# Performance work log

Hardware: AMD Instinct MI355X
Metric: run time of the kernel (lower is better)

## Reference

```python
"""Hybrid decoder trunk: DEPTH layers, each one pre-RMSNorm parallel-head-group mixer sub-layer.

Inputs:  x (BATCH, SEQ, D_MODEL) f32, mem (BATCH, N_MEM, D_MODEL) f32, positions (BATCH, SEQ) int32,
         per-layer parameters stacked on a leading DEPTH axis.
Output:  (BATCH, SEQ, D_MODEL) residual stream after DEPTH layers.

Per layer: h = RMSNorm(x); one combined input projection of h whose columns are partitioned into
  [attn q | attn k | attn v | attn gate | ssm u | ssm gate | xattn q | xattn gate];
  group A: causal sliding-window GQA (window 128) with QK-norm, rotary and learned per-head sinks,
           evaluated on banded 128-blocks (each query block sees its own and the previous key block);
  group B: S5-style complex-diagonal SSM, 16-channel groups each driving a 64-dim complex state
           (ZOH discretisation, associative scan), y = Re(C h) + D u, GELU, GLU;
  group C: 4-head cross-attention into the memory tokens (QK-norm, position free);
  each group output * SiLU(its gate); concatenation over groups -> one output projection -> residual add.
"""
import math
import jax, jax.numpy as jnp
from jax import lax
import numpy as np

D_MODEL = 1024
BATCH = 8
SEQ = 4096
DEPTH = 4

EPS = 1e-6
ROPE_THETA = 10000.0
NEG_INF = -1e30
HEAD_DIM = 64
N_Q_HEADS = 8
N_KV_HEADS = 2
GQA_GROUP = N_Q_HEADS // N_KV_HEADS
WINDOW = 128
BLOCK = 128
ATTN_WIDTH = N_Q_HEADS * HEAD_DIM
KV_WIDTH = N_KV_HEADS * HEAD_DIM
SSM_CH = 16
SSM_GROUPS = 32
SSM_STATE = 64
SSM_WIDTH = SSM_GROUPS * SSM_CH
N_MEM = 256
X_HEADS = 4
X_HEAD_DIM = 128
X_WIDTH = X_HEADS * X_HEAD_DIM

MIX_WIDTH = ATTN_WIDTH + SSM_WIDTH + X_WIDTH
SPLIT_SIZES = (ATTN_WIDTH, KV_WIDTH, KV_WIDTH, ATTN_WIDTH, SSM_WIDTH, SSM_WIDTH, X_WIDTH, X_WIDTH)
IN_WIDTH = sum(SPLIT_SIZES)
SPLIT_POINTS = tuple(int(v) for v in np.cumsum(SPLIT_SIZES)[:-1])


def _rms(x, g):
    xf = x.astype(jnp.float32)
    y = xf * lax.rsqrt(jnp.mean(xf * xf, axis=-1, keepdims=True) + EPS)
    return (y * g.astype(jnp.float32)).astype(x.dtype)


def _rope(x, pos):
    half = x.shape[-1] // 2
    inv = ROPE_THETA ** (-jnp.arange(half, dtype=jnp.float32) / half)
    ang = pos.astype(jnp.float32)[..., None] * inv
    cos = jnp.cos(ang)[:, :, None, :]
    sin = jnp.sin(ang)[:, :, None, :]
    xf = x.astype(jnp.float32)
    x1, x2 = xf[..., :half], xf[..., half:]
    out = jnp.concatenate([x1 * cos - x2 * sin, x2 * cos + x1 * sin], axis=-1)
    return out.astype(x.dtype)


def _sliding_window_attn(q, k, v, sinks):
    b, s = q.shape[0], q.shape[1]
    nb = s // BLOCK
    qb = q.reshape(b, nb, BLOCK, N_KV_HEADS, GQA_GROUP, HEAD_DIM)
    kb = k.reshape(b, nb, BLOCK, N_KV_HEADS, HEAD_DIM)
    vb = v.reshape(b, nb, BLOCK, N_KV_HEADS, HEAD_DIM)
    zk = jnp.zeros_like(kb[:, :1])
    kk = jnp.concatenate([jnp.concatenate([zk, kb[:, :-1]], axis=1), kb], axis=2)
    vv = jnp.concatenate([jnp.concatenate([zk, vb[:, :-1]], axis=1), vb], axis=2)
    scale = 1.0 / math.sqrt(HEAD_DIM)
    sc = jnp.einsum('bnqhgd,bnkhd->bnhgqk', qb, kk).astype(jnp.float32) * scale
    i = jnp.arange(BLOCK)[:, None]
    j = jnp.arange(2 * BLOCK)[None, :]
    band = (j >= i + BLOCK - WINDOW + 1) & (j <= i + BLOCK)
    first = (jnp.arange(nb) > 0)[:, None, None] | (j >= BLOCK)[None]
    valid = band[None] & first
    sc = jnp.where(valid[None, :, None, None], sc, NEG_INF)
    sink = sinks.astype(jnp.float32).reshape(N_KV_HEADS, GQA_GROUP)[None, None, :, :, None, None]
    m = jnp.maximum(jnp.max(sc, axis=-1, keepdims=True), sink)
    p = jnp.exp(sc - m)
    p = p / (jnp.sum(p, axis=-1, keepdims=True) + jnp.exp(sink - m))
    o = jnp.einsum('bnhgqk,bnkhd->bnqhgd', p.astype(v.dtype), vv)
    return o.reshape(b, s, ATTN_WIDTH)


def _ssm_scan_combine(e1, e2):
    a1r, a1i, b1r, b1i = e1
    a2r, a2i, b2r, b2i = e2
    return (a1r * a2r - a1i * a2i,
            a1r * a2i + a1i * a2r,
            a2r * b1r - a2i * b1i + b2r,
            a2r * b1i + a2i * b1r + b2i)


def _s5(u, lam_re, lam_im, log_dt, b_re, b_im, c_re, c_im, d_skip, w_glu, b_glu):
    b, s = u.shape[0], u.shape[1]
    f32 = jnp.float32
    uf = u.astype(f32).reshape(b, s, SSM_GROUPS, SSM_CH)
    lr, li = lam_re.astype(f32), lam_im.astype(f32)
    dt = jnp.exp(log_dt.astype(f32))[:, None]
    mag = jnp.exp(lr * dt)
    ar, ai = mag * jnp.cos(li * dt), mag * jnp.sin(li * dt)
    den = lr * lr + li * li
    fr = ((ar - 1.0) * lr + ai * li) / den
    fi = (ai * lr - (ar - 1.0) * li) / den
    br, bi = b_re.astype(f32), b_im.astype(f32)
    bbr = fr[..., None] * br - fi[..., None] * bi
    bbi = fr[..., None] * bi + fi[..., None] * br
    xr = jnp.einsum('bsgc,gpc->bsgp', uf, bbr)
    xi = jnp.einsum('bsgc,gpc->bsgp', uf, bbi)
    a_r = jnp.broadcast_to(ar[None, None], (1, s, SSM_GROUPS, SSM_STATE))
    a_i = jnp.broadcast_to(ai[None, None], (1, s, SSM_GROUPS, SSM_STATE))
    _, _, hr, hi = lax.associative_scan(_ssm_scan_combine, (a_r, a_i, xr, xi), axis=1)
    y = (jnp.einsum('bsgp,gcp->bsgc', hr, c_re.astype(f32))
         - jnp.einsum('bsgp,gcp->bsgc', hi, c_im.astype(f32)))
    y = (y + d_skip.astype(f32).reshape(SSM_GROUPS, SSM_CH) * uf).reshape(b, s, SSM_WIDTH)
    y = jax.nn.gelu(y)
    y = y * jax.nn.sigmoid(y @ w_glu.astype(f32) + b_glu.astype(f32))
    return y.astype(u.dtype)


def _mem_cross_attn(q, k, v):
    b, s = q.shape[0], q.shape[1]
    sc = jnp.einsum('bshd,bmhd->bhsm', q, k).astype(jnp.float32) / math.sqrt(X_HEAD_DIM)
    p = jax.nn.softmax(sc, axis=-1)
    o = jnp.einsum('bhsm,bmhd->bshd', p.astype(v.dtype), v)
    return o.reshape(b, s, X_WIDTH)


def setup_inputs(seed: int = 0) -> dict:
    key = jax.random.key(seed)
    ks = jax.random.split(key, 24)
    f32 = jnp.float32
    nrm = lambda k, shape, std: jax.random.normal(k, shape, f32) * std
    x = nrm(ks[0], (BATCH, SEQ, D_MODEL), 1.0)
    mem = nrm(ks[1], (BATCH, N_MEM, D_MODEL), 1.0)
    offset = jax.random.randint(ks[2], (BATCH, 1), 0, 4096, dtype=jnp.int32)
    positions = offset + jnp.arange(SEQ, dtype=jnp.int32)[None, :]
    norm_g = 1.0 + nrm(ks[3], (DEPTH, D_MODEL), 0.02)
    w_in = nrm(ks[4], (DEPTH, D_MODEL, IN_WIDTH), D_MODEL ** -0.5)
    q_norm_g = 1.0 + nrm(ks[5], (DEPTH, HEAD_DIM), 0.02)
    k_norm_g = 1.0 + nrm(ks[6], (DEPTH, HEAD_DIM), 0.02)
    sinks = nrm(ks[7], (DEPTH, N_Q_HEADS), 0.5)
    lam_re = -0.5 + nrm(ks[8], (DEPTH, SSM_GROUPS, SSM_STATE), 0.01)
    lam_im = (math.pi * jnp.arange(SSM_STATE, dtype=f32))[None, None, :] + nrm(ks[9], (DEPTH, SSM_GROUPS, SSM_STATE), 0.01)
    log_dt = jax.random.uniform(ks[10], (DEPTH, SSM_GROUPS), f32, math.log(1e-3), math.log(1e-1))
    b_re = nrm(ks[11], (DEPTH, SSM_GROUPS, SSM_STATE, SSM_CH), (2.0 * SSM_CH) ** -0.5)
    b_im = nrm(ks[12], (DEPTH, SSM_GROUPS, SSM_STATE, SSM_CH), (2.0 * SSM_CH) ** -0.5)
    c_re = nrm(ks[13], (DEPTH, SSM_GROUPS, SSM_CH, SSM_STATE), (2.0 * SSM_STATE) ** -0.5)
    c_im = nrm(ks[14], (DEPTH, SSM_GROUPS, SSM_CH, SSM_STATE), (2.0 * SSM_STATE) ** -0.5)
    d_skip = nrm(ks[15], (DEPTH, SSM_WIDTH), 1.0)
    w_glu = nrm(ks[16], (DEPTH, SSM_WIDTH, SSM_WIDTH), SSM_WIDTH ** -0.5)
    b_glu = nrm(ks[17], (DEPTH, SSM_WIDTH), 0.02)
    mem_norm_g = 1.0 + nrm(ks[18], (DEPTH, D_MODEL), 0.02)
    w_mem_kv = nrm(ks[19], (DEPTH, D_MODEL, 2 * X_WIDTH), D_MODEL ** -0.5)
    xq_norm_g = 1.0 + nrm(ks[20], (DEPTH, X_HEAD_DIM), 0.02)
    xk_norm_g = 1.0 + nrm(ks[21], (DEPTH, X_HEAD_DIM), 0.02)
    w_out = nrm(ks[22], (DEPTH, MIX_WIDTH, D_MODEL), (MIX_WIDTH * 2.0 * DEPTH) ** -0.5)
    return {"x": x, "mem": mem, "positions": positions, "norm_g": norm_g, "w_in": w_in,
            "q_norm_g": q_norm_g, "k_norm_g": k_norm_g, "sinks": sinks,
            "lam_re": lam_re, "lam_im": lam_im, "log_dt": log_dt,
            "b_re": b_re, "b_im": b_im, "c_re": c_re, "c_im": c_im, "d_skip": d_skip,
            "w_glu": w_glu, "b_glu": b_glu, "mem_norm_g": mem_norm_g, "w_mem_kv": w_mem_kv,
            "xq_norm_g": xq_norm_g, "xk_norm_g": xk_norm_g, "w_out": w_out}


def reference(x, mem, positions, norm_g, w_in, q_norm_g, k_norm_g, sinks, lam_re, lam_im, log_dt,
              b_re, b_im, c_re, c_im, d_skip, w_glu, b_glu, mem_norm_g, w_mem_kv,
              xq_norm_g, xk_norm_g, w_out):
    b, s = x.shape[0], x.shape[1]
    for l in range(DEPTH):
        h = _rms(x, norm_g[l])
        z = h @ w_in[l]
        aq, ak, av, ag, su, sg, xq, xg = jnp.split(z, SPLIT_POINTS, axis=-1)
        aq = _rope(_rms(aq.reshape(b, s, N_Q_HEADS, HEAD_DIM), q_norm_g[l]), positions)
        ak = _rope(_rms(ak.reshape(b, s, N_KV_HEADS, HEAD_DIM), k_norm_g[l]), positions)
        av = av.reshape(b, s, N_KV_HEADS, HEAD_DIM)
        out_a = _sliding_window_attn(aq, ak, av, sinks[l]) * jax.nn.silu(ag)
        out_b = _s5(su, lam_re[l], lam_im[l], log_dt[l], b_re[l], b_im[l], c_re[l], c_im[l],
                    d_skip[l], w_glu[l], b_glu[l]) * jax.nn.silu(sg)
        mkv = _rms(mem, mem_norm_g[l]) @ w_mem_kv[l]
        mk, mv = jnp.split(mkv, 2, axis=-1)
        mk = _rms(mk.reshape(b, N_MEM, X_HEADS, X_HEAD_DIM), xk_norm_g[l])
        mv = mv.reshape(b, N_MEM, X_HEADS, X_HEAD_DIM)
        xq = _rms(xq.reshape(b, s, X_HEADS, X_HEAD_DIM), xq_norm_g[l])
        out_c = _mem_cross_attn(xq, mk, mv) * jax.nn.silu(xg)
        y = jnp.concatenate([out_a, out_b, out_c], axis=-1) @ w_out[l]
        x = x + y.astype(x.dtype)
    return x
```

## Files before the change

### kernel.hip

```cpp
#include <hip/hip_runtime.h>
#include <cstdio>
#include <stdint.h>
#include <math.h>

constexpr int D_MODEL = 1024, BATCH = 8, SEQ = 4096, DEPTH = 4, MTOK = BATCH * SEQ;
constexpr int HD = 64, NQH = 8, NKVH = 2, WINDOW = 128;
constexpr int SSM_CH = 16, SSM_G = 32, SSM_P = 64, SSM_W = 512, N_MEM = 256, XH = 4, XHD = 128;
constexpr int MIX_W = 1536, IN_W = 3328;
constexpr int ZQ = 0, ZK = 512, ZV = 640, ZG = 768, ZU = 1280, ZSG = 1792, ZXQ = 2304, ZXG = 2816;
constexpr float EPS = 1e-6f;

typedef unsigned short bf16_t;
__device__ __forceinline__ bf16_t f2bf(float f) { _Float16 h = (_Float16)f; return __builtin_bit_cast(unsigned short, h); }
__device__ __forceinline__ float bf2f(bf16_t h) { return (float)__builtin_bit_cast(_Float16, h); }
__device__ __forceinline__ float sigmoidf_(float x) { return __builtin_amdgcn_rcpf(1.f + __expf(-x)); }
__device__ __forceinline__ float siluf_(float x) { return x * sigmoidf_(x); }
__device__ __forceinline__ float gelu_tanh(float x) { const float c = 0.7978845608028654f; float u = c * (x + 0.044715f * x * x * x); return 0.5f * x * (1.f + tanhf(u)); }
__device__ __forceinline__ float wave_sum(float v) {
#pragma unroll
    for (int o = 1; o < 64; o <<= 1) v += __shfl_xor(v, o);
    return v;
}

constexpr size_t MiB = 1u << 20;
// ... 53 lines not shown
struct SkipOrder : StaticOrder {
    int skip;
    __host__ __device__ void init2(int M, int N, int G_, int c_, int skip_) { init(M, N - BM, G_, c_); skip = skip_; }
    __host__ __device__ bool next(int i, Unit& u) const { if (!StaticOrder::next(i, u)) return false; if (u.pn >= skip) { u.pn += 1; u.c0 = u.pn * BM; } return true; }
};
struct DeferOrder {
    int nM, pn, G, c;
    __host__ __device__ void init(int M, int G_, int c_, int pn_) { nM = M / BM; G = G_; c = c_; pn = pn_; }
    __host__ __device__ bool next(int i, Unit& u) const { const int L = i * G + c; if (L >= nM) return false; u.pm = L; u.pn = pn; u.c0 = pn * BM; u.half = 0; u.idx = i; return true; }
    __device__ __forceinline__ void a_ready(const Unit&) const {}
    __device__ __forceinline__ void done(const Unit&) const {}
};
struct MemTailOrder {
    int k, stride, nM, nwg;
    __host__ __device__ void init(int M, int N, int G, int c, int first) { nM = M / BM; nwg = nM * (N / BM); k = c - first; stride = G - first; }
    __host__ __device__ bool next(int i, Unit& u) const {
        if (k < 0) return false;
        const int L = i * stride + k; if (L >= nwg) return false;
        u.pm = L % nM; u.pn = L / nM; u.c0 = u.pn * BM; u.half = 0; u.idx = i; return true;
    }
    __device__ __forceinline__ void a_ready(const Unit&) const {}
    __device__ __forceinline__ void done(const Unit&) const {}
};
__device__ __forceinline__ unsigned pk_f16(float lo, float hi) { f16x2 v = {(_Float16)lo, (_Float16)hi}; return __builtin_bit_cast(unsigned, v); }
__device__ __forceinline__ float h_lo(unsigned w) { return (float)__builtin_bit_cast(_Float16, (unsigned short)(w & 0xffffu)); }
__device__ __forceinline__ float h_hi(unsigned w) { return (float)__builtin_bit_cast(_Float16, (unsigned short)(w >> 16)); }

struct EpiZ {
    static constexpr bool PERM = true, AFTER_DRAIN = false;
    bf16_t* Z; const PG8_LAS float* rstd_lds; const bf16_t* rope; const float* qg; const float* kg;
    __device__ __forceinline__ void operator()(const f32x4 (&acc)[2][2][4][2], const Unit& u, int wr, int wc, int fr, int fq) const {
        const int row0 = u.pm * BM + wr * 64 + fr, cw = u.c0 + wc * 64, col0 = cw + 8 * fq;
        const bool is_q = cw < ZK, is_k = (cw >= ZK) && (cw < ZV), is_gate = (cw >= ZG && cw < ZU) || (cw >= ZSG && cw < ZXQ) || (cw >= ZXG);
        f32x4 g0a = {1.f, 1.f, 1.f, 1.f}, g0b = g0a, g1a = g0a, g1b = g0a; float qs = 1.f;
        if (is_q || is_k) { const float* g = is_q ? qg : kg; g0a = *(const f32x4*)(g + 8 * fq); g0b = *(const f32x4*)(g + 8 * fq + 4); g1a = *(const f32x4*)(g + 32 + 8 * fq); g1b = *(const f32x4*)(g + 36 + 8 * fq);
            if (is_q) qs = 0.125f * 1.4426950408889634f; }
#pragma unroll
        for (int ai = 0; ai < 2; ++ai)
#pragma unroll
            for (int m = 0; m < 4; ++m) { const int r = row0 + ai * HALF + m * 16;
                const float rs = rstd_lds[u.idx * 256 + wr * 64 + ai * HALF + m * 16 + fr];
                f32x4 a0 = acc[ai][0][m][0] * rs, a1 = acc[ai][0][m][1] * rs, b0 = acc[ai][1][m][0] * rs, b1 = acc[ai][1][m][1] * rs;
                if (is_q || is_k) {
                    float hs = ((a0[0] * a0[0] + a0[1] * a0[1]) + (a0[2] * a0[2] + a0[3] * a0[3])) + ((a1[0] * a1[0] + a1[1] * a1[1]) + (a1[2] * a1[2] + a1[3] * a1[3]))
                             + ((b0[0] * b0[0] + b0[1] * b0[1]) + (b0[2] * b0[2] + b0[3] * b0[3])) + ((b1[0] * b1[0] + b1[1] * b1[1]) + (b1[2] * b1[2] + b1[3] * b1[3]));
                    hs += __shfl_xor(hs, 16); hs += __shfl_xor(hs, 32);
// ... 5 lines not shown
                    const f32x4 ra0 = (a0 * c0 - b0 * n0) * qs, ra1 = (a1 * c1 - b1 * n1) * qs, rb0 = (b0 * c0 + a0 * n0) * qs, rb1 = (b1 * c1 + a1 * n1) * qs;
                    a0 = ra0; a1 = ra1; b0 = rb0; b1 = rb1;
                } else if (is_gate) {
#pragma unroll
                    for (int j = 0; j < 4; ++j) { a0[j] = a0[j] * sigmoidf_(a0[j]); a1[j] = a1[j] * sigmoidf_(a1[j]); b0[j] = b0[j] * sigmoidf_(b0[j]); b1[j] = b1[j] * sigmoidf_(b1[j]); }
                }
                bf16_t* rowp = Z + (size_t)r * IN_W + col0;
                u32x4 w; w.x = pk_f16(a0[0], a0[1]); w.y = pk_f16(a0[2], a0[3]); w.z = pk_f16(a1[0], a1[1]); w.w = pk_f16(a1[2], a1[3]); *(u32x4*)(rowp) = w;
                w.x = pk_f16(b0[0], b0[1]); w.y = pk_f16(b0[2], b0[3]); w.z = pk_f16(b1[0], b1[1]); w.w = pk_f16(b1[2], b1[3]); *(u32x4*)(rowp + 32) = w; }
    }
};
struct EpiGlu {
    static constexpr bool PERM = true, AFTER_DRAIN = false;
    const bf16_t* Y2; const bf16_t* Z; const float* bg; bf16_t* MIX;
    __device__ __forceinline__ void operator()(const f32x4 (&acc)[2][2][4][2], const Unit& u, int wr, int wc, int fr, int fq) const {
        const int row0 = u.pm * BM + wr * 64 + fr, col0 = u.c0 + wc * 64 + 8 * fq;
#pragma unroll
        for (int bj = 0; bj < 2; ++bj) { const int c = col0 + bj * 32;
            const f32x4 b0 = *(const f32x4*)(bg + c), b1 = *(const f32x4*)(bg + c + 4);
#pragma unroll
            for (int ai = 0; ai < 2; ++ai)
#pragma unroll
                for (int m = 0; m < 4; ++m) { const int r = row0 + ai * HALF + m * 16;
                    const u32x4 yv = *(const u32x4*)(Y2 + (size_t)r * SSM_W + c), sv = *(const u32x4*)(Z + (size_t)r * IN_W + ZSG + c);
                    const f32x4 a0 = acc[ai][bj][m][0] + b0, a1 = acc[ai][bj][m][1] + b1;
                    float o[8];
#pragma unroll
                    for (int j = 0; j < 4; ++j) { const unsigned yw = yv[j], sw = sv[j];
                        const float g0 = (j < 2) ? a0[2 * j] : a1[2 * j - 4], g1 = (j < 2) ? a0[2 * j + 1] : a1[2 * j - 3];
                        o[2 * j] = h_lo(yw) * sigmoidf_(g0) * h_lo(sw); o[2 * j + 1] = h_hi(yw) * sigmoidf_(g1) * h_hi(sw); }
                    u32x4 w; w.x = pk_f16(o[0], o[1]); w.y = pk_f16(o[2], o[3]); w.z = pk_f16(o[4], o[5]); w.w = pk_f16(o[6], o[7]);
                    *(u32x4*)(MIX + (size_t)r * MIX_W + 512 + c) = w; } }
    }
};
template <int MODE> struct EpiOut {
    static constexpr bool PERM = true, AFTER_DRAIN = false;
    const float* xin; float* xout; bf16_t* XB; float* sumsq;
    __device__ __forceinline__ void operator()(const f32x4 (&acc)[2][2][4][2], const Unit& u, int wr, int wc, int fr, int fq) const {
        const int row0 = u.pm * BM + wr * 64 + fr, col0 = u.c0 + wc * 64 + 8 * fq;
#pragma unroll
        for (int ai = 0; ai < 2; ++ai)
#pragma unroll
            for (int m = 0; m < 4; ++m) { const int r = row0 + ai * HALF + m * 16; const size_t off = (size_t)r * D_MODEL + col0; float ss = 0.f;
#pragma unroll
                for (int bj = 0; bj < 2; ++bj) { f32x4 x0, x1;
                    if (MODE == 0) { x0 = *(const f32x4*)(xin + off + bj * 32); x1 = *(const f32x4*)(xin + off + bj * 32 + 4); }
                    else { const u32x4 xv = *(const u32x4*)(XB + off + bj * 32); x0 = (f32x4){h_lo(xv.x), h_hi(xv.x), h_lo(xv.y), h_hi(xv.y)}; x1 = (f32x4){h_lo(xv.z), h_hi(xv.z), h_lo(xv.w), h_hi(xv.w)}; }
// ... 1 lines not shown
                    if (MODE == 2) { *(f32x4*)(xout + off + bj * 32) = o0; *(f32x4*)(xout + off + bj * 32 + 4) = o1; }
                    else { u32x4 w; w.x = pk_f16(o0[0], o0[1]); w.y = pk_f16(o0[2], o0[3]); w.z = pk_f16(o1[0], o1[1]); w.w = pk_f16(o1[2], o1[3]); *(u32x4*)(XB + off + bj * 32) = w;
                        ss += ((o0[0] * o0[0] + o0[1] * o0[1]) + (o0[2] * o0[2] + o0[3] * o0[3])) + ((o1[0] * o1[0] + o1[1] * o1[1]) + (o1[2] * o1[2] + o1[3] * o1[3])); } }
                if (MODE != 2) { ss += __shfl_xor(ss, 16); ss += __shfl_xor(ss, 32);
                    if (fq == 0) sumsq[(size_t)r * 16 + (u.c0 >> 8) * 4 + wc] = ss; } }
    }
};
struct EpiMemF32 {
    static constexpr bool PERM = false, AFTER_DRAIN = false;
    float* C; int ldc; const float* rstd;
    __device__ __forceinline__ void operator()(const f32x4 (&acc)[2][2][4][2], const Unit& u, int wr, int wc, int fr, int fq) const {
        const int row0 = u.pm * BM + wr * 64 + fr, col0 = u.c0 + wc * 32 + 4 * fq;
#pragma unroll
        for (int ai = 0; ai < 2; ++ai)
#pragma unroll
            for (int m = 0; m < 4; ++m) { const int r = row0 + ai * HALF + m * 16; const float rs = rstd[r]; float* rowp = C + (size_t)r * ldc + col0;
#pragma unroll
                for (int bj = 0; bj < 2; ++bj)
#pragma unroll
                    for (int n = 0; n < 2; ++n) *(f32x4*)(rowp + bj * HALF + n * 16) = acc[ai][bj][m][n] * rs; }
    }
};

template <class Epi, class Sched, bool ALIGN_EPI>
__device__ __forceinline__ void gemm_phase(PG8_LAS unsigned char* lds, const Gemm g, const Sched& S, const Epi& E) {
    int tid = threadIdx.x; asm volatile("" : "+v"(tid)); const int wid = __builtin_amdgcn_readfirstlane(tid >> 6), lane = tid & 63, wr = wid >> 2, wc = wid & 3, fr = lane & 15, fq = lane >> 4;
    const int K = g.K, nt = K / BK;
    unsigned voffA[2], voffB[2];
#pragma unroll
    for (int i = 0; i < 2; ++i) { int R, C; stage_rc(tid * 16 + i * 8192, R, C); const int Rb = Epi::PERM ? (64 * (R >> 5) + perm32(R & 31)) : R;
        voffA[i] = (unsigned)(R * K + C) * 2u; voffB[i] = (unsigned)(Rb * K + C) * 2u; }
    const size_t kstep = (size_t)(BK * 2);
    const size_t hstep = (size_t)HALF * K * 2;
    const size_t tstep = 2 * hstep;
    const size_t bhs = Epi::PERM ? (size_t)32 * K * 2 : hstep;
    const unsigned ldsw = (unsigned)wid * 1024u;
    const int aoff = lds_byte(wr * 64 + fr, fq * 8), boff = lds_byte(wc * 32 + fr, fq * 8);
#define PG8_SA(b, h) (((b) * 2 + (h)) * HTB)
#define PG8_SB(b, h) ((4 + (b) * 2 + (h)) * HTB)
#define PG8_STAGE(bufoff, gbase, voff) do { _Pragma("unroll") for (int _i = 0; _i < 2; ++_i) \
        __builtin_amdgcn_global_load_lds((const unsigned*)((const char*)(gbase) + (voff)[_i]), (PG8_LAS unsigned*)(lds + (bufoff) + ldsw + _i * 8192), 16, 0, 0); } while (0)
#define PG8_LDA(dst, b, h) do { _Pragma("unroll") for (int m = 0; m < 4; ++m) _Pragma("unroll") for (int k = 0; k < 2; ++k) dst[m][k] = *(const PG8_LAS f16x8*)(lds + PG8_SA(b, h) + aoff + m * 2048 + k * 1024); } while (0)
#define PG8_LDB(dst, b, h) do { _Pragma("unroll") for (int n = 0; n < 2; ++n) _Pragma("unroll") for (int k = 0; k < 2; ++k) dst[n][k] = *(const PG8_LAS f16x8*)(lds + PG8_SB(b, h) + boff + n * 2048 + k * 1024); } while (0)
#define PG8_MMA(ai, bj, At, Bt) do { __builtin_amdgcn_s_setprio(1); _Pragma("unroll") for (int m = 0; m < 4; ++m) _Pragma("unroll") for (int n = 0; n < 2; ++n) _Pragma("unroll") for (int k = 0; k < 2; ++k) \
        acc[ai][bj][m][n] = __builtin_amdgcn_mfma_f32_16x16x32_f16(Bt[n][k], At[m][k], acc[ai][bj][m][n], 0, 0, 0); __builtin_amdgcn_s_setprio(0); } while (0)
#define PG8_WAIT_V(n) asm volatile("s_waitcnt vmcnt(" #n ")" ::: "memory")
#define PG8_WAIT_L(n) asm volatile("s_waitcnt lgkmcnt(" #n ")" ::: "memory")
#define PG8_BAR __builtin_amdgcn_s_barrier()
#define PG8_SCHED __builtin_amdgcn_sched_barrier(0)
    Unit cur, nxt; int ui = 0;
    if (!S.next(0, cur)) return;
    f32x4 acc[2][2][4][2];
#pragma unroll
    for (int a = 0; a < 2; ++a)
#pragma unroll
        for (int b = 0; b < 2; ++b)
#pragma unroll
            for (int m = 0; m < 4; ++m)
#pragma unroll
                for (int n = 0; n < 2; ++n) acc[a][b][m][n] = (f32x4){0.f, 0.f, 0.f, 0.f};
    f16x8 At[4][2], B0[2][2], B1[2][2];
    const char* cA = (const char*)g.A + (size_t)cur.pm * tstep; const char* cB = (const char*)g.Bt + (size_t)cur.c0 * K * 2;
    S.a_ready(cur);
    PG8_STAGE(PG8_SB(0, 0), cB, voffB); PG8_STAGE(PG8_SB(0, 1), cB + bhs, voffB); PG8_STAGE(PG8_SA(0, 0), cA, voffA); PG8_STAGE(PG8_SA(0, 1), cA + hstep, voffA);
    if (wr == 1) PG8_BAR;
    PG8_WAIT_V(2); PG8_BAR;
    PG8_STAGE(PG8_SB(1, 0), cB + kstep, voffB); PG8_STAGE(PG8_SA(1, 0), cA + kstep, voffA); PG8_STAGE(PG8_SB(1, 1), cB + bhs + kstep, voffB);
    PG8_WAIT_V(6); PG8_BAR;
    for (;;) {
        const bool has_next = S.next(ui + 1, nxt);
        const char* nA = has_next ? (const char*)g.A + (size_t)nxt.pm * tstep : cA; const char* nB = has_next ? (const char*)g.Bt + (size_t)nxt.c0 * K * 2 : cB;
        for (int t = 0; t < nt; t += 2) {
            const bool last = (t == nt - 2);
            const char* a1 = cA + (size_t)(t + 1) * kstep;
            const char* a2 = last ? nA : cA + (size_t)(t + 2) * kstep; const char* b2 = last ? nB : cB + (size_t)(t + 2) * kstep;
            const char* a3 = a2 + kstep; const char* b3 = b2 + kstep;
            if (last && has_next) S.a_ready(nxt);
            PG8_LDB(B0, 0, 0); PG8_LDB(B1, 0, 1); PG8_SCHED; PG8_LDA(At, 0, 0); PG8_STAGE(PG8_SA(1, 1), a1 + hstep, voffA);
            PG8_WAIT_V(8); PG8_WAIT_L(0); PG8_BAR; PG8_MMA(0, 0, At, B0); if (!cur.half) PG8_MMA(0, 1, At, B1); PG8_BAR; PG8_SCHED;
            PG8_LDA(At, 0, 1); PG8_STAGE(PG8_SB(0, 0), b2, voffB); PG8_STAGE(PG8_SB(0, 1), b2 + bhs, voffB); PG8_STAGE(PG8_SA(0, 0), a2, voffA);
            PG8_WAIT_V(8); PG8_WAIT_L(0); PG8_BAR; PG8_MMA(1, 0, At, B0); if (!cur.half) PG8_MMA(1, 1, At, B1); PG8_BAR; PG8_SCHED;
            PG8_LDB(B0, 1, 0); PG8_LDB(B1, 1, 1); PG8_SCHED; PG8_LDA(At, 1, 0); PG8_STAGE(PG8_SA(0, 1), a2 + hstep, voffA);
            PG8_WAIT_V(8); PG8_WAIT_L(0); PG8_BAR; PG8_MMA(0, 0, At, B0); if (!cur.half) PG8_MMA(0, 1, At, B1); PG8_BAR; PG8_SCHED;
            PG8_LDA(At, 1, 1); PG8_STAGE(PG8_SB(1, 0), b3, voffB); PG8_STAGE(PG8_SB(1, 1), b3 + bhs, voffB); PG8_STAGE(PG8_SA(1, 0), a3, voffA);
            PG8_WAIT_V(8); PG8_WAIT_L(0); PG8_BAR; PG8_MMA(1, 0, At, B0); if (!cur.half) PG8_MMA(1, 1, At, B1); PG8_BAR; PG8_SCHED;
        }
        if constexpr (ALIGN_EPI) { if (wr == 0) PG8_BAR; }
        E(acc, cur, wr, wc, fr, fq); S.done(cur);
        if (!has_next) break;
#pragma unroll
        for (int a = 0; a < 2; ++a)
#pragma unroll
            for (int b = 0; b < 2; ++b)
#pragma unroll
                for (int m = 0; m < 4; ++m)
#pragma unroll
                    for (int n = 0; n < 2; ++n) acc[a][b][m][n] = (f32x4){0.f, 0.f, 0.f, 0.f};
        cur = nxt; cA = nA; cB = nB; ++ui;
        if constexpr (ALIGN_EPI) { if (wr == 1) PG8_BAR; }
    }
    PG8_WAIT_V(0);
    if constexpr (!ALIGN_EPI) { if (wr == 0) PG8_BAR; }
    PG8_BAR;
#undef PG8_SA
#undef PG8_SB
#undef PG8_STAGE
#undef PG8_LDA
#undef PG8_LDB
#undef PG8_MMA
#undef PG8_WAIT_V
#undef PG8_WAIT_L
#undef PG8_BAR
#undef PG8_SCHED
}
}

constexpr int NWAVES = 8, NTHREADS = 512;
constexpr int LDS_BYTES = 155648;
constexpr int LDSCTL_OFF = 154624;
#define LAS __attribute__((address_space(3)))
typedef unsigned v4u __attribute__((ext_vector_type(4)));
typedef float f32x4 __attribute__((ext_vector_type(4)));

struct Params {
    const float* x; const float* mem; const int* pos; const float* norm_g; const float* w_in; const float* q_norm_g; const float* k_norm_g; const float* sinks;
    const float* lam_re; const float* lam_im; const float* log_dt; const float* b_re; const float* b_im; const float* c_re; const float* c_im; const float* d_skip;
    const float* w_glu; const float* b_glu; const float* mem_norm_g; const float* w_mem_kv; const float* xq_norm_g; const float* xk_norm_g; const float* w_out;
    float* out; unsigned char* ws;
};

__device__ __forceinline__ void p0_transpose_item(const float* W, int K, int N, const float* scale, bf16_t* WT, LAS float* scr, int item, int lane) {
    const int nblk = N / 64, kb = item / nblk, nb = item % nblk, k0 = 64 * kb, n0 = 64 * nb;
    const int lr = lane >> 4, lc = (lane & 15) * 4;
#pragma unroll 4
    for (int i = 0; i < 16; ++i) { const int kk = 4 * i + lr; const float sc = scale ? scale[k0 + kk] : 1.f; const f32x4 v = *(const f32x4*)(W + (size_t)(k0 + kk) * N + n0 + lc);
        LAS float* d = scr + kk * 65 + lc; d[0] = v[0] * sc; d[1] = v[1] * sc; d[2] = v[2] * sc; d[3] = v[3] * sc; }
    asm volatile("s_waitcnt lgkmcnt(0)" ::: "memory");
    const int c = lane & 7;
#pragma unroll
    for (int j = 0; j < 8; ++j) { const int n = (lane >> 3) + 8 * j; const LAS float* s = scr + (8 * c) * 65 + n;
        v4u o; o.x = pg8::pk_f16(s[0 * 65], s[1 * 65]); o.y = pg8::pk_f16(s[2 * 65], s[3 * 65]); o.z = pg8::pk_f16(s[4 * 65], s[5 * 65]); o.w = pg8::pk_f16(s[6 * 65], s[7 * 65]);
        *(v4u*)(WT + (size_t)(n0 + n) * K + k0 + 8 * c) = o; }
// ... 192 lines not shown
            f32x16 p[4];
#pragma unroll
            for (int t = 0; t < 4; ++t) { const int kt = 4 * hf2 + t; f32x16 acc = {};
#pragma unroll
                for (int d0 = 0; d0 < 8; ++d0) acc = __builtin_amdgcn_mfma_f32_32x32x16_f16(*(const LAS f16x8*)(lds + ((kt * 8 + d0) * 64 + lane) * 16), qf[d0], acc, 0, 0, 0);
                p[t] = acc; asm volatile("" ::: "memory"); }
            float mx = -INFINITY;
#pragma unroll
            for (int t = 0; t < 4; ++t)
#pragma unroll
                for (int r = 0; r < 16; ++r) mx = fmaxf(mx, p[t][r]);
            mx = fmaxf(mx, __shfl_xor(mx, 32));
            float l = 0.f;
#pragma unroll
            for (int t = 0; t < 4; ++t) { const f32x16 dv = p[t] - mx;
#pragma unroll
                for (int r = 0; r < 16; ++r) p[t][r] = __builtin_amdgcn_exp2f(dv[r]);
                pa[hf2][t][0] = pack8(p[t], 0); pa[hf2][t][1] = pack8(p[t], 1); l = sum8_f16(pa[hf2][t][0], l); l = sum8_f16(pa[hf2][t][1], l); }
            l += __shfl_xor(l, 32);
            mh[hf2] = mx; lh[hf2] = l;
        }
        const float mm = fmaxf(mh[0], mh[1]); const float e0 = __builtin_amdgcn_exp2f(mh[0] - mm), e1 = __builtin_amdgcn_exp2f(mh[1] - mm);
        const float linv = __builtin_amdgcn_rcpf(lh[0] * e0 + lh[1] * e1); const float f0 = e0 * linv, f1 = e1 * linv;
#pragma unroll
        for (int db = 0; db < 4; ++db) { f32x16 o0 = {}, o1 = {};
#pragma unroll
            for (int t = 0; t < 4; ++t) {
#pragma unroll
                for (int s2 = 0; s2 < 2; ++s2) { o0 = __builtin_amdgcn_mfma_f32_32x32x16_f16(*(const LAS f16x8*)(lds + 65536 + (((t * 4 + db) * 2 + s2) * 64 + lane) * 16), pa[0][t][s2], o0, 0, 0, 0);
                    o1 = __builtin_amdgcn_mfma_f32_32x32x16_f16(*(const LAS f16x8*)(lds + 65536 + ((((4 + t) * 4 + db) * 2 + s2) * 64 + lane) * 16), pa[1][t][s2], o1, 0, 0, 0); }
                asm volatile("" ::: "memory"); }
            { LAS unsigned char* st = lds + 131072 + wave * 2560; const int erow = lane >> 1, ehs = lane & 1;
              const size_t tok = (size_t)qbase + erow; const int col = h * XHD + 32 * db + 16 * ehs;
              const v4u ga = *(const v4u*)(Z + tok * IN_W + ZXG + col), gb = *(const v4u*)(Z + tok * IN_W + ZXG + col + 8);
              stage_ot2(st, 80, 0, o0, f0, o1, f1, ql, hi);
              const v4u a0 = *(const LAS v4u*)(st + erow * 80 + ehs * 32), a1 = *(const LAS v4u*)(st + erow * 80 + ehs * 32 + 16);
              *(v4u*)(MIX + tok * MIX_W + 1024 + col) = pk_mul8(a0, ga); *(v4u*)(MIX + tok * MIX_W + 1024 + col + 8) = pk_mul8(a1, gb); }
            asm volatile("" ::: "memory"); }
    }
    __syncthreads();
}
__device__ __forceinline__ void phase_attn_c(const Params& P, int layer, LAS unsigned char* lds, int vcu, int G) {
    for (int it = vcu; it < BATCH * XH * 8; it += G) attn_c_item(P, layer, lds, it);
}
__device__ __forceinline__ void phase_memfin(const Params& P, int vcu, int G) {
    const int tid = opaque_tid(), lane = tid & 63, wave = __builtin_amdgcn_readfirstlane(tid >> 6);
    const float* mkv = (const float*)(P.ws + WS_Y2);
    for (int it = vcu * NWAVES + wave; it < DEPTH * BATCH * N_MEM; it += G * NWAVES) {
        const int l = it / (BATCH * N_MEM), row = it % (BATCH * N_MEM), b = row / N_MEM, key = row % N_MEM;
        const float* r = mkv + (size_t)row * (DEPTH * 1024) + l * 1024; const float* xkg = P.xk_norm_g + l * XHD; const float* xqg = P.xq_norm_g + l * XHD;
        const int kt = key >> 5, kl = key & 31, sK = kl >> 4, h2 = ((kl & 15) >> 2) & 1, jj = 4 * ((kl & 15) >> 3) + (kl & 3);
        for (int h = 0; h < XH; ++h) {
            bf16_t* KF = (bf16_t*)(P.ws + WS_MK) + (size_t)((l * BATCH + b) * XH + h) * (8 * 8 * 64 * 8);
            bf16_t* VF = (bf16_t*)(P.ws + WS_MV) + (size_t)((l * BATCH + b) * XH + h) * (8 * 4 * 2 * 64 * 8);
            float v[2]; v[0] = r[h * XHD + lane]; v[1] = r[h * XHD + 64 + lane];
            const float s = wave_sum(v[0] * v[0] + v[1] * v[1]); const float rs = rsqrtf(s * (1.f / XHD) + EPS);
#pragma unroll
// ... 32 lines not shown
        if (j == 0 && co == ci) acc += P.d_skip[l * SSM_W + g * SSM_CH + co];
        kj[i] = acc; }
    __syncthreads();
    unsigned char* base = P.ws + WS_SSMP + (size_t)item * SSMC_STRIDE;
    bf16_t* WE = (bf16_t*)(base + SSMC_WE); bf16_t* WC = (bf16_t*)(base + SSMC_WC); bf16_t* KJ = (bf16_t*)(base + SSMC_KJ);
    for (int i = tid; i < 64 * 512; i += NTHREADS) { const int f = i >> 9, e = i & 511, ln = e >> 3, j = e & 7, mt = f >> 4, sx = f & 15, r = ln & 31, hh = ln >> 5;
        const int R = 32 * mt + r, p = R >> 1, ri = R & 1, ci = 8 * hh + j; const float er = apw[((15 - sx) * 64 + p) * 2], ei = apw[((15 - sx) * 64 + p) * 2 + 1], br = bbar[(p * 16 + ci) * 2], bi = bbar[(p * 16 + ci) * 2 + 1];
        WE[i] = f2bf(ri ? (er * bi + ei * br) : (er * br - ei * bi)); }
    for (int i = tid; i < 9216 / 2; i += NTHREADS) KJ[i] = (i < 16 * 256) ? f2bf(kj[i]) : (bf16_t)0;
    for (int i = tid; i < 64 * 512; i += NTHREADS) { const int f = i >> 9, e = i & 511, ln = e >> 3, j = e & 7, mt = f >> 3, kc = f & 7, r = ln & 31, hh = ln >> 5;
        const int t = 2 * mt + (r >> 4), co = r & 15, p = 8 * kc + 4 * hh + (j >> 1), ri = j & 1; const float er = apw[((t + 1) * 64 + p) * 2], ei = apw[((t + 1) * 64 + p) * 2 + 1];
        const float cr = c_re[co * SSM_P + p], cim = c_im[co * SSM_P + p]; WC[i] = f2bf(ri ? -(cr * ei + cim * er) : (cr * er - cim * ei)); }
    if (tid < 64) { float* a16 = (float*)(P.ws + WS_A16) + (size_t)(item * 64 + tid) * 4; a16[0] = apw[(16 * 64 + tid) * 2]; a16[1] = apw[(16 * 64 + tid) * 2 + 1];
        const int gp = (l * SSM_G + g) * SSM_P + tid; const double lr = P.lam_re[gp], li = P.lam_im[gp]; const double mag = exp(lr * dt * 512.0); double sn, cs; sincos(li * dt * 512.0, &sn, &cs);
        a16[2] = (float)(mag * cs); a16[3] = (float)(mag * sn); }
    __syncthreads();
}
__device__ __forceinline__ void phase_ssm_consts(const Params& P, LAS unsigned char* lds, int vcu, int G) {
    for (int it = vcu; it < DEPTH * SSM_G; it += G) ssm_consts_item(P, lds, it);
}
__device__ __forceinline__ float gelu_tanh_fast(float x) {
    const float u = 0.7978845608028654f * (x + 0.044715f * x * x * x); return x * __builtin_amdgcn_rcpf(1.f + __expf(-2.f * u)); }

constexpr int SSM_EH = 0, SSM_EHP = 272, SSM_WX = 69632, SSM_KJ = SSM_WX + 65536, SSM_CHS = SSM_KJ + 9216;
static_assert(SSM_CHS + 4096 <= LDSCTL_OFF, "ssm lds map");
__device__ __forceinline__ void ssm_item(const Params& P, int layer, LAS unsigned char* lds, int item) {
    const int tid = opaque_tid(), lane = tid & 63, wave = __builtin_amdgcn_readfirstlane(tid >> 6);
    const int g = item >> 3, b = item & 7;
    const bf16_t* Z = (const bf16_t*)(P.ws + WS_Z); bf16_t* Y2 = (bf16_t*)(P.ws + WS_Y2);
    const unsigned char* cbase = P.ws + WS_SSMP + (size_t)(layer * SSM_G + g) * SSMC_STRIDE;
    const int nl = lane & 31, hh = lane >> 5;
    typedef float f32x2v __attribute__((ext_vector_type(2)));
#pragma unroll
    for (int i = 0; i < 8; ++i) { const int f = wave * 8 + i;
        __builtin_amdgcn_global_load_lds((const unsigned*)(cbase + SSMC_WE + f * 1024 + lane * 16), (LAS unsigned*)(lds + SSM_WX + f * 1024), 16, 0, 0); }
    __builtin_amdgcn_global_load_lds((const unsigned*)(cbase + SSMC_KJ + wave * 1024 + lane * 16), (LAS unsigned*)(lds + SSM_KJ + wave * 1024), 16, 0, 0);
    if (wave == 0) __builtin_amdgcn_global_load_lds((const unsigned*)(cbase + SSMC_KJ + 8192 + lane * 16), (LAS unsigned*)(lds + SSM_KJ + 8192), 16, 0, 0);
    const int n = 32 * wave + nl;
    const bf16_t* up = Z + (size_t)(b * SEQ + 16 * n) * IN_W + ZU + g * SSM_CH + 8 * hh;
    f16x8 uf[16];
#pragma unroll
    for (int sx = 0; sx < 16; ++sx) uf[sx] = *(const f16x8*)(up + (size_t)sx * IN_W);
    const float* a16p = (const float*)(P.ws + WS_A16) + (size_t)((layer * SSM_G + g) * 64 + lane) * 4;
    const float a16r = a16p[0], a16i = a16p[1], a5r = a16p[2], a5i = a16p[3];
    asm volatile("s_waitcnt vmcnt(0)" ::: "memory");
    __syncthreads();
    {
        f32x16 ae[4] = {};
// ... 29 lines not shown
            *(LAS unsigned*)(eh + k * SSM_EHP) = pg8::pk_f16(sr, si);
            const float nr = a16r * sr - a16i * si + er, ni = a16r * si + a16i * sr + ei; sr = nr; si = ni; }
    }
    asm volatile("s_waitcnt vmcnt(0)" ::: "memory");
    __syncthreads();
    const int rhi = nl >> 4, co = nl & 15;
    const LAS unsigned char* kjl = lds + SSM_KJ + co * 32 + hh * 16;
#pragma unroll
    for (int mh = 0; mh < 2; ++mh) {
        f32x16 ay[4] = {};
#pragma unroll
        for (int sx = 0; sx < 16; ++sx) {
#pragma unroll
            for (int i = 0; i < 4; ++i) { const int mt = 4 * mh + i; const int lag0 = 2 * mt - sx;
                if (lag0 + 1 >= 0) { const int lag = lag0 + rhi; const int row = (lag0 >= 0) ? lag : (rhi ? 0 : 16);
                    ay[i] = __builtin_amdgcn_mfma_f32_32x32x16_f16(*(const LAS f16x8*)(kjl + row * 512), uf[sx], ay[i], 0, 0, 0); } }
            if ((sx & 1) == 1) asm volatile("" ::: "memory"); }
#pragma unroll
        for (int kc = 0; kc < 8; ++kc) { const f16x8 hfr = *(const LAS f16x8*)(lds + SSM_EH + n * SSM_EHP + 32 * kc + 16 * hh);
#pragma unroll
            for (int i = 0; i < 4; ++i) { const int mt = 4 * mh + i;
                ay[i] = __builtin_amdgcn_mfma_f32_32x32x16_f16(*(const LAS f16x8*)(lds + SSM_WX + ((mt * 8 + kc) * 64 + lane) * 16), hfr, ay[i], 0, 0, 0); }
            if ((kc & 1) == 1) asm volatile("" ::: "memory"); }
#pragma unroll
        for (int i = 0; i < 4; ++i) { const int mt = 4 * mh + i;
#pragma unroll
            for (int q = 0; q < 4; ++q) { const int t = 2 * mt + (q >> 1), co0 = 8 * (q & 1) + 4 * hh;
                pg8::u32x2 w; w.x = pg8::pk_f16(gelu_tanh_fast(ay[i][4 * q]), gelu_tanh_fast(ay[i][4 * q + 1])); w.y = pg8::pk_f16(gelu_tanh_fast(ay[i][4 * q + 2]), gelu_tanh_fast(ay[i][4 * q + 3]));
                *(pg8::u32x2*)(Y2 + (size_t)(b * SEQ + 16 * n + t) * SSM_W + g * SSM_CH + co0) = w; } }
    }
    __syncthreads();
}
__device__ __forceinline__ void phase_ssm(const Params& P, int layer, LAS unsigned char* lds, int vcu, int G) {
    for (int it = vcu; it < SSM_G * BATCH; it += G) ssm_item(P, layer, lds, it);
}


#define XB_TMO      128
#define XB_XCNT(j)  (256  + 64 * (j))
#define XB_XSUB(j)  (1280 + 64 * (j))
#define XB_XGEN(j)  (2304 + 64 * (j))
#define XB_TOP      3328
#define XB_TOPGEN   3392
#define XCD_BAR_WORDS 3456
#define XB_SPIN_CAP (1u << 18)
__device__ __forceinline__ unsigned xb_ld(unsigned* p)              { return __hip_atomic_load(p, __ATOMIC_RELAXED, __HIP_MEMORY_SCOPE_AGENT); }
__device__ __forceinline__ unsigned xb_add(unsigned* p, unsigned v) { return __hip_atomic_fetch_add(p, v, __ATOMIC_RELAXED, __HIP_MEMORY_SCOPE_AGENT); }
__device__ __forceinline__ unsigned xb_xcc_id() { return (unsigned)__builtin_amdgcn_s_getreg((3 << 11) | 20) & 0xFu; }
#define XB_SPIN(cond, bar) do { unsigned _sp = 0; while (cond) { __builtin_amdgcn_s_sleep(1); \
    if ((++_sp & 255u) == 0u) { if (xb_ld(&(bar)[XB_TMO])) break; if (_sp > XB_SPIN_CAP) { atomicAdd(&(bar)[XB_TMO], 1u); break; } } } } while (0)
struct XcdBarrier { unsigned* bar; unsigned x; volatile LAS unsigned* st; };
__device__ __forceinline__ XcdBarrier xcd_barrier_post(unsigned* bar, volatile LAS unsigned* st) {
// ... 57 lines not shown
}
constexpr int DEFER_TILE = 8;
__device__ __forceinline__ bool defer_mode(int layer, int G) { return layer > 0 && G == 256; }
__device__ __forceinline__ void run_inproj(const Params& P, int layer, LAS unsigned char* lds, int G, int bx) {
    unsigned char* ws = P.ws;
    pg8::Gemm g{(const bf16_t*)(ws + WS_XB), (const bf16_t*)(ws + WS_WIN) + (size_t)layer * IN_W * D_MODEL, MTOK, IN_W, D_MODEL};
    if (defer_mode(layer, G)) { pg8::SkipOrder S; S.init2(g.M, g.N, G, bx, DEFER_TILE); LAS float* rl = inproj_rstd_to_lds(P, lds, S);
        pg8::EpiZ E{(bf16_t*)(ws + WS_Z), rl, (const bf16_t*)(ws + WS_ROPE), P.q_norm_g + layer * HD, P.k_norm_g + layer * HD}; pg8::gemm_phase<pg8::EpiZ, pg8::SkipOrder, true>(lds, g, S, E); }
    else { pg8::StaticOrder S; S.init(g.M, g.N, G, bx); LAS float* rl = inproj_rstd_to_lds(P, lds, S);
        pg8::EpiZ E{(bf16_t*)(ws + WS_Z), rl, (const bf16_t*)(ws + WS_ROPE), P.q_norm_g + layer * HD, P.k_norm_g + layer * HD}; pg8::gemm_phase<pg8::EpiZ, pg8::StaticOrder, true>(lds, g, S, E); }
}
__device__ __forceinline__ void run_inproj_tail(const Params& P, int layer, LAS unsigned char* lds, int G, int bx) {
    if (!defer_mode(layer, G)) return;
    unsigned char* ws = P.ws;
    pg8::Gemm g{(const bf16_t*)(ws + WS_XB), (const bf16_t*)(ws + WS_WIN) + (size_t)layer * IN_W * D_MODEL, MTOK, IN_W, D_MODEL};
    pg8::DeferOrder S; S.init(g.M, G, bx, DEFER_TILE); LAS float* rl = inproj_rstd_to_lds(P, lds, S);
    pg8::EpiZ E{(bf16_t*)(ws + WS_Z), rl, (const bf16_t*)(ws + WS_ROPE), P.q_norm_g + layer * HD, P.k_norm_g + layer * HD};
    pg8::gemm_phase<pg8::EpiZ, pg8::DeferOrder, true>(lds, g, S, E);
}
__device__ __forceinline__ void run_glu(const Params& P, int layer, LAS unsigned char* lds, int G, int bx) {
    unsigned char* ws = P.ws;
    pg8::Gemm g{(const bf16_t*)(ws + WS_Y2), (const bf16_t*)(ws + WS_WGLU) + (size_t)layer * SSM_W * SSM_W, MTOK, SSM_W, SSM_W}; pg8::StaticOrder S; S.init(g.M, g.N, G, bx);
    pg8::EpiGlu E{(const bf16_t*)(ws + WS_Y2), (const bf16_t*)(ws + WS_Z), P.b_glu + layer * SSM_W, (bf16_t*)(ws + WS_MIX)};
    pg8::gemm_phase<pg8::EpiGlu, pg8::StaticOrder, true>(lds, g, S, E);
}
__device__ __forceinline__ void run_outproj(const Params& P, int layer, LAS unsigned char* lds, int G, int bx) {
    unsigned char* ws = P.ws;
    pg8::Gemm g{(const bf16_t*)(ws + WS_MIX), (const bf16_t*)(ws + WS_WOUT) + (size_t)layer * D_MODEL * MIX_W, MTOK, D_MODEL, MIX_W}; pg8::StaticOrder S; S.init(g.M, g.N, G, bx);
    if (layer == 0) { pg8::EpiOut<0> E{P.x, P.out, (bf16_t*)(ws + WS_XB), (float*)(ws + WS_SUMSQ)}; pg8::gemm_phase<pg8::EpiOut<0>, pg8::StaticOrder, true>(lds, g, S, E); }
    else if (layer + 1 < DEPTH) { pg8::EpiOut<1> E{P.x, P.out, (bf16_t*)(ws + WS_XB), (float*)(ws + WS_SUMSQ)}; pg8::gemm_phase<pg8::EpiOut<1>, pg8::StaticOrder, true>(lds, g, S, E); }
    else { pg8::EpiOut<2> E{P.x, P.out, (bf16_t*)(ws + WS_XB), (float*)(ws + WS_SUMSQ)}; pg8::gemm_phase<pg8::EpiOut<2>, pg8::StaticOrder, true>(lds, g, S, E); }
}
__device__ __forceinline__ void run_memgemm(const Params& P, LAS unsigned char* lds, int G, int bx) {
    unsigned char* ws = P.ws;
    pg8::Gemm g{(const bf16_t*)(ws + WS_MEMB), (const bf16_t*)(ws + WS_WMEM), BATCH * N_MEM, DEPTH * 1024, D_MODEL}; pg8::MemTailOrder S; S.init(g.M, g.N, G, bx, ((MTOK / 256) * (IN_W / 256)) % G);
    pg8::EpiMemF32 E{(float*)(ws + WS_Y2), DEPTH * 1024, (const float*)(ws + WS_MISC)};
    pg8::gemm_phase<pg8::EpiMemF32, pg8::MemTailOrder, true>(lds, g, S, E);
}


template <class T> __device__ __forceinline__ T* as_global(unsigned long long v) { return (T*)(__attribute__((address_space(1))) T*)v; }
__device__ __forceinline__ Params load_params() {
    typedef const volatile unsigned long long __attribute__((address_space(4)))* kp_t;
    kp_t kp = (kp_t)__builtin_amdgcn_kernarg_segment_ptr();
    Params q;
    q.x = as_global<const float>(kp[0]); q.mem = as_global<const float>(kp[1]); q.pos = as_global<const int>(kp[2]); q.norm_g = as_global<const float>(kp[3]);
    q.w_in = as_global<const float>(kp[4]); q.q_norm_g = as_global<const float>(kp[5]); q.k_norm_g = as_global<const float>(kp[6]); q.sinks = as_global<const float>(kp[7]);
// ... 60 lines not shown
```

Before: 2.071 ms.

## Store SSM output in channel-group-major layout and hoist cross-attn gate loads

The SSM scan now writes its GELU output Y2 in a channel-group-major layout, with each 16-channel group stored contiguously over all tokens. It stages the output through LDS so the global stores become full 16-byte writes instead of scattered 8-byte writes. The GLU GEMM gains a templated A-operand layout policy to read this new layout, and its epilogue reads Y2 through the same addressing. Separately, the cross-attention epilogue now issues all gate loads before the MFMA loop to hide their latency. LDS size is raised to fit the transpose buffer, which may reduce occupancy headroom.

```diff
diff --git a/kernel.hip b/kernel.hip
--- a/kernel.hip
+++ b/kernel.hip
@@ -99,6 +99,19 @@
     __device__ __forceinline__ void a_ready(const Unit&) const {}
     __device__ __forceinline__ void done(const Unit&) const {}
 };
+struct ARowMajor {
+    __device__ static __forceinline__ unsigned voff(int R, int C, int K) { return (unsigned)(R * K + C) * 2u; }
+    __device__ static __forceinline__ size_t kstep(int) { return (size_t)(BK * 2); }
+    __device__ static __forceinline__ size_t hstep(int K) { return (size_t)HALF * K * 2; }
+    __device__ static __forceinline__ size_t base(int pm, int K) { return (size_t)pm * 2 * HALF * K * 2; }
+};
+struct AGroupMajor {
+    __device__ static __forceinline__ unsigned voff(int R, int C, int) { return (unsigned)((C >> 4) * (MTOK * 32) + R * 32 + (C & 15) * 2); }
+    __device__ static __forceinline__ size_t kstep(int) { return (size_t)4 * MTOK * 32; }
+    __device__ static __forceinline__ size_t hstep(int) { return (size_t)HALF * 32; }
+    __device__ static __forceinline__ size_t base(int pm, int) { return (size_t)pm * 256 * 32; }
+};
+__device__ __forceinline__ size_t gm_off(int row, int c) { return ((size_t)(c >> 4) * MTOK + row) * 16 + (c & 15); }
 __device__ __forceinline__ unsigned pk_f16(float lo, float hi) { f16x2 v = {(_Float16)lo, (_Float16)hi}; return __builtin_bit_cast(unsigned, v); }
 __device__ __forceinline__ float h_lo(unsigned w) { return (float)__builtin_bit_cast(_Float16, (unsigned short)(w & 0xffffu)); }
 __device__ __forceinline__ float h_hi(unsigned w) { return (float)__builtin_bit_cast(_Float16, (unsigned short)(w >> 16)); }
@@ -150,7 +163,7 @@
             for (int ai = 0; ai < 2; ++ai)
 #pragma unroll
                 for (int m = 0; m < 4; ++m) { const int r = row0 + ai * HALF + m * 16;
-                    const u32x4 yv = *(const u32x4*)(Y2 + (size_t)r * SSM_W + c), sv = *(const u32x4*)(Z + (size_t)r * IN_W + ZSG + c);
+                    const u32x4 yv = *(const u32x4*)(Y2 + gm_off(r, c)), sv = *(const u32x4*)(Z + (size_t)r * IN_W + ZSG + c);
                     const f32x4 a0 = acc[ai][bj][m][0] + b0, a1 = acc[ai][bj][m][1] + b1;
                     float o[8];
 #pragma unroll
@@ -198,18 +211,17 @@
     }
 };
 
-template <class Epi, class Sched, bool ALIGN_EPI>
+template <class Epi, class Sched, bool ALIGN_EPI, class AL = ARowMajor>
 __device__ __forceinline__ void gemm_phase(PG8_LAS unsigned char* lds, const Gemm g, const Sched& S, const Epi& E) {
     int tid = threadIdx.x; asm volatile("" : "+v"(tid)); const int wid = __builtin_amdgcn_readfirstlane(tid >> 6), lane = tid & 63, wr = wid >> 2, wc = wid & 3, fr = lane & 15, fq = lane >> 4;
     const int K = g.K, nt = K / BK;
     unsigned voffA[2], voffB[2];
 #pragma unroll
     for (int i = 0; i < 2; ++i) { int R, C; stage_rc(tid * 16 + i * 8192, R, C); const int Rb = Epi::PERM ? (64 * (R >> 5) + perm32(R & 31)) : R;
-        voffA[i] = (unsigned)(R * K + C) * 2u; voffB[i] = (unsigned)(Rb * K + C) * 2u; }
+        voffA[i] = AL::voff(R, C, K); voffB[i] = (unsigned)(Rb * K + C) * 2u; }
     const size_t kstep = (size_t)(BK * 2);
-    const size_t hstep = (size_t)HALF * K * 2;
-    const size_t tstep = 2 * hstep;
-    const size_t bhs = Epi::PERM ? (size_t)32 * K * 2 : hstep;
+    const size_t hstep = AL::hstep(K), akstep = AL::kstep(K);
+    const size_t bhs = Epi::PERM ? (size_t)32 * K * 2 : (size_t)HALF * K * 2;
     const unsigned ldsw = (unsigned)wid * 1024u;
     const int aoff = lds_byte(wr * 64 + fr, fq * 8), boff = lds_byte(wc * 32 + fr, fq * 8);
 #define PG8_SA(b, h) (((b) * 2 + (h)) * HTB)
@@ -236,21 +248,21 @@
 #pragma unroll
                 for (int n = 0; n < 2; ++n) acc[a][b][m][n] = (f32x4){0.f, 0.f, 0.f, 0.f};
     f16x8 At[4][2], B0[2][2], B1[2][2];
-    const char* cA = (const char*)g.A + (size_t)cur.pm * tstep; const char* cB = (const char*)g.Bt + (size_t)cur.c0 * K * 2;
+    const char* cA = (const char*)g.A + AL::base(cur.pm, K); const char* cB = (const char*)g.Bt + (size_t)cur.c0 * K * 2;
     S.a_ready(cur);
     PG8_STAGE(PG8_SB(0, 0), cB, voffB); PG8_STAGE(PG8_SB(0, 1), cB + bhs, voffB); PG8_STAGE(PG8_SA(0, 0), cA, voffA); PG8_STAGE(PG8_SA(0, 1), cA + hstep, voffA);
     if (wr == 1) PG8_BAR;
     PG8_WAIT_V(2); PG8_BAR;
-    PG8_STAGE(PG8_SB(1, 0), cB + kstep, voffB); PG8_STAGE(PG8_SA(1, 0), cA + kstep, voffA); PG8_STAGE(PG8_SB(1, 1), cB + bhs + kstep, voffB);
+    PG8_STAGE(PG8_SB(1, 0), cB + kstep, voffB); PG8_STAGE(PG8_SA(1, 0), cA + akstep, voffA); PG8_STAGE(PG8_SB(1, 1), cB + bhs + kstep, voffB);
     PG8_WAIT_V(6); PG8_BAR;
     for (;;) {
         const bool has_next = S.next(ui + 1, nxt);
-        const char* nA = has_next ? (const char*)g.A + (size_t)nxt.pm * tstep : cA; const char* nB = has_next ? (const char*)g.Bt + (size_t)nxt.c0 * K * 2 : cB;
+        const char* nA = has_next ? (const char*)g.A + AL::base(nxt.pm, K) : cA; const char* nB = has_next ? (const char*)g.Bt + (size_t)nxt.c0 * K * 2 : cB;
         for (int t = 0; t < nt; t += 2) {
             const bool last = (t == nt - 2);
-            const char* a1 = cA + (size_t)(t + 1) * kstep;
-            const char* a2 = last ? nA : cA + (size_t)(t + 2) * kstep; const char* b2 = last ? nB : cB + (size_t)(t + 2) * kstep;
-            const char* a3 = a2 + kstep; const char* b3 = b2 + kstep;
+            const char* a1 = cA + (size_t)(t + 1) * akstep;
+            const char* a2 = last ? nA : cA + (size_t)(t + 2) * akstep; const char* b2 = last ? nB : cB + (size_t)(t + 2) * kstep;
+            const char* a3 = a2 + akstep; const char* b3 = b2 + kstep;
             if (last && has_next) S.a_ready(nxt);
             PG8_LDB(B0, 0, 0); PG8_LDB(B1, 0, 1); PG8_SCHED; PG8_LDA(At, 0, 0); PG8_STAGE(PG8_SA(1, 1), a1 + hstep, voffA);
             PG8_WAIT_V(8); PG8_WAIT_L(0); PG8_BAR; PG8_MMA(0, 0, At, B0); if (!cur.half) PG8_MMA(0, 1, At, B1); PG8_BAR; PG8_SCHED;
@@ -292,8 +304,8 @@
 }
 
 constexpr int NWAVES = 8, NTHREADS = 512;
-constexpr int LDS_BYTES = 155648;
-constexpr int LDSCTL_OFF = 154624;
+constexpr int LDS_BYTES = 163840;
+constexpr int LDSCTL_OFF = 162816;
 #define LAS __attribute__((address_space(3)))
 typedef unsigned v4u __attribute__((ext_vector_type(4)));
 typedef float f32x4 __attribute__((ext_vector_type(4)));
@@ -532,6 +544,10 @@
         }
         const float mm = fmaxf(mh[0], mh[1]); const float e0 = __builtin_amdgcn_exp2f(mh[0] - mm), e1 = __builtin_amdgcn_exp2f(mh[1] - mm);
         const float linv = __builtin_amdgcn_rcpf(lh[0] * e0 + lh[1] * e1); const float f0 = e0 * linv, f1 = e1 * linv;
+        const int erow = lane >> 1, ehs = lane & 1; const size_t tok = (size_t)qbase + erow;
+        v4u gall[4][2];
+#pragma unroll
+        for (int db = 0; db < 4; ++db) { const int col = h * XHD + 32 * db + 16 * ehs; gall[db][0] = *(const v4u*)(Z + tok * IN_W + ZXG + col); gall[db][1] = *(const v4u*)(Z + tok * IN_W + ZXG + col + 8); }
 #pragma unroll
         for (int db = 0; db < 4; ++db) { f32x16 o0 = {}, o1 = {};
 #pragma unroll
@@ -540,9 +556,8 @@
                 for (int s2 = 0; s2 < 2; ++s2) { o0 = __builtin_amdgcn_mfma_f32_32x32x16_f16(*(const LAS f16x8*)(lds + 65536 + (((t * 4 + db) * 2 + s2) * 64 + lane) * 16), pa[0][t][s2], o0, 0, 0, 0);
                     o1 = __builtin_amdgcn_mfma_f32_32x32x16_f16(*(const LAS f16x8*)(lds + 65536 + ((((4 + t) * 4 + db) * 2 + s2) * 64 + lane) * 16), pa[1][t][s2], o1, 0, 0, 0); }
                 asm volatile("" ::: "memory"); }
-            { LAS unsigned char* st = lds + 131072 + wave * 2560; const int erow = lane >> 1, ehs = lane & 1;
-              const size_t tok = (size_t)qbase + erow; const int col = h * XHD + 32 * db + 16 * ehs;
-              const v4u ga = *(const v4u*)(Z + tok * IN_W + ZXG + col), gb = *(const v4u*)(Z + tok * IN_W + ZXG + col + 8);
+            { LAS unsigned char* st = lds + 131072 + wave * 2560; const int col = h * XHD + 32 * db + 16 * ehs;
+              const v4u ga = gall[db][0], gb = gall[db][1];
               stage_ot2(st, 80, 0, o0, f0, o1, f1, ql, hi);
               const v4u a0 = *(const LAS v4u*)(st + erow * 80 + ehs * 32), a1 = *(const LAS v4u*)(st + erow * 80 + ehs * 32 + 16);
               *(v4u*)(MIX + tok * MIX_W + 1024 + col) = pk_mul8(a0, ga); *(v4u*)(MIX + tok * MIX_W + 1024 + col + 8) = pk_mul8(a1, gb); }
@@ -621,8 +636,8 @@
 __device__ __forceinline__ float gelu_tanh_fast(float x) {
     const float u = 0.7978845608028654f * (x + 0.044715f * x * x * x); return x * __builtin_amdgcn_rcpf(1.f + __expf(-2.f * u)); }
 
-constexpr int SSM_EH = 0, SSM_EHP = 272, SSM_WX = 69632, SSM_KJ = SSM_WX + 65536, SSM_CHS = SSM_KJ + 9216;
-static_assert(SSM_CHS + 4096 <= LDSCTL_OFF, "ssm lds map");
+constexpr int SSM_EH = 0, SSM_EHP = 272, SSM_WX = 69632, SSM_KJ = SSM_WX + 65536, SSM_CHS = SSM_KJ + 9216, SSM_TR = SSM_CHS;
+static_assert(SSM_CHS + 4096 <= LDSCTL_OFF && SSM_TR + 8 * 2304 <= LDSCTL_OFF, "ssm lds map");
 __device__ __forceinline__ void ssm_item(const Params& P, int layer, LAS unsigned char* lds, int item) {
     const int tid = opaque_tid(), lane = tid & 63, wave = __builtin_amdgcn_readfirstlane(tid >> 6);
     const int g = item >> 3, b = item & 7;
@@ -698,12 +713,17 @@
             for (int i = 0; i < 4; ++i) { const int mt = 4 * mh + i;
                 ay[i] = __builtin_amdgcn_mfma_f32_32x32x16_f16(*(const LAS f16x8*)(lds + SSM_WX + ((mt * 8 + kc) * 64 + lane) * 16), hfr, ay[i], 0, 0, 0); }
             if ((kc & 1) == 1) asm volatile("" ::: "memory"); }
+        LAS unsigned char* tr = lds + SSM_TR + wave * 2304;
 #pragma unroll
         for (int i = 0; i < 4; ++i) { const int mt = 4 * mh + i;
 #pragma unroll
-            for (int q = 0; q < 4; ++q) { const int t = 2 * mt + (q >> 1), co0 = 8 * (q & 1) + 4 * hh;
-                pg8::u32x2 w; w.x = pg8::pk_f16(gelu_tanh_fast(ay[i][4 * q]), gelu_tanh_fast(ay[i][4 * q + 1])); w.y = pg8::pk_f16(gelu_tanh_fast(ay[i][4 * q + 2]), gelu_tanh_fast(ay[i][4 * q + 3]));
-                *(pg8::u32x2*)(Y2 + (size_t)(b * SEQ + 16 * n + t) * SSM_W + g * SSM_CH + co0) = w; } }
+            for (int q = 0; q < 4; ++q) { v2u w; w.x = pg8::pk_f16(gelu_tanh_fast(ay[i][4 * q]), gelu_tanh_fast(ay[i][4 * q + 1])); w.y = pg8::pk_f16(gelu_tanh_fast(ay[i][4 * q + 2]), gelu_tanh_fast(ay[i][4 * q + 3]));
+                *(LAS v2u*)(tr + nl * 72 + (q >> 1) * 32 + (q & 1) * 16 + hh * 8) = w; }
+#pragma unroll
+            for (int r2 = 0; r2 < 2; ++r2) { const int n2 = (lane >> 2) + 16 * r2, qt = lane & 3;
+                const v2u lo = *(const LAS v2u*)(tr + n2 * 72 + qt * 16), hi2 = *(const LAS v2u*)(tr + n2 * 72 + qt * 16 + 8);
+                *(v4u*)(Y2 + ((size_t)g * MTOK + b * SEQ + 16 * (32 * wave + n2) + 2 * mt) * 16 + qt * 8) = (v4u){lo.x, lo.y, hi2.x, hi2.y}; }
+            asm volatile("" ::: "memory"); }
     }
     __syncthreads();
 }
@@ -807,7 +827,7 @@
     unsigned char* ws = P.ws;
     pg8::Gemm g{(const bf16_t*)(ws + WS_Y2), (const bf16_t*)(ws + WS_WGLU) + (size_t)layer * SSM_W * SSM_W, MTOK, SSM_W, SSM_W}; pg8::StaticOrder S; S.init(g.M, g.N, G, bx);
     pg8::EpiGlu E{(const bf16_t*)(ws + WS_Y2), (const bf16_t*)(ws + WS_Z), P.b_glu + layer * SSM_W, (bf16_t*)(ws + WS_MIX)};
-    pg8::gemm_phase<pg8::EpiGlu, pg8::StaticOrder, true>(lds, g, S, E);
+    pg8::gemm_phase<pg8::EpiGlu, pg8::StaticOrder, true, pg8::AGroupMajor>(lds, g, S, E);
 }
 __device__ __forceinline__ void run_outproj(const Params& P, int layer, LAS unsigned char* lds, int G, int bx) {
     unsigned char* ws = P.ws;
```

After: 2.041 ms. Within noise of the previous version (-1.4%).
